# Optimization experiments

Measured on AMD Instinct MI355X. Metric: run time of the kernel, lower is better.

The kernel has to match this reference:

```python
"""One inference step of a hybrid diffusion / flow-matching backbone: DEPTH interleaved layers.

Layer i uses token mixer (i mod 3): 0 = chunked gMLP spatial gating (chunks of 128 positions,
8 head groups), 1 = 2-D neighbourhood attention over the latent grid (min(8, ROWS) x 16 window,
learned 2-D relative position bias, QK-norm) with all context keys joined in one softmax,
2 = short gated convolution y = W_out(B * conv3(C * W_in x)). Every layer is followed by a
squared-ReLU MLP. Every sub-layer is pre-RMSNorm + adaLN (shift, scale, gate from SiLU(cond)
through a per-layer linear map); latent tokens use cond = c, context tokens use cond = c_ctx.
Context tokens read only context tokens; latent tokens read latents plus (in attention layers)
all context keys, taken from the cache in the denoising group.

Inputs:
  x_prompt (BATCH, SEQ, D_MODEL)               context tokens of new requests (group i)
  x_sample (DEC_BATCH, DEC_SEQ, D_MODEL)       noisy latent tokens (group ii), grid width GRID_W
  cache_k  (DEC_BATCH, N_B, PAST_LEN, N_HEADS, HEAD_DIM)  cached context keys (after QK-norm)
  cache_v  (DEC_BATCH, N_B, PAST_LEN, N_HEADS, HEAD_DIM)  cached context values
  c        (DEC_BATCH, D_MODEL)                conditioning of the denoising requests
  c_ctx    (D_MODEL,)                          learned context modulation vector
  followed by the weights.
Output tuple:
  y_prompt    (BATCH, SEQ, D_MODEL)
  y_sample    (DEC_BATCH, DEC_SEQ, D_MODEL)
  new_cache_k (BATCH, N_B, SEQ, N_HEADS, HEAD_DIM)
  new_cache_v (BATCH, N_B, SEQ, N_HEADS, HEAD_DIM)
"""
import jax
import jax.numpy as jnp
from jax import lax

D_MODEL = 1024
BATCH = 16
SEQ = 256
DEPTH = 4
DEC_BATCH = 8
DEC_SEQ = 1024
PAST_LEN = 512

GRID_W = 64
N_MIX = 3
N_A = (DEPTH + 2) // 3
N_B = (DEPTH + 1) // 3
N_C = DEPTH // 3
CHUNK = 128
A_HALF = 2 * D_MODEL
A_GROUPS = 8
N_HEADS = 16
HEAD_DIM = D_MODEL // N_HEADS
WIN_ROWS_MAX = 8
WIN_COLS = 16
CONV_W = 3
D_FF = 4 * D_MODEL
EPS = 1e-6


def rms_norm(x, g):
    xf = x.astype(jnp.float32)
    y = xf * lax.rsqrt(jnp.mean(xf * xf, axis=-1, keepdims=True) + EPS)
    return (y * g.astype(jnp.float32)).astype(x.dtype)


def modulation(cond, w, b):
    m = jax.nn.silu(cond) @ w + b
    return jnp.split(m[:, None, :], 6, axis=-1)


def modulate(h, shift, scale):
    return h * (1 + scale) + shift


def sq_relu_mlp(h, w1, w2):
    return jnp.square(jax.nn.relu(h @ w1)) @ w2


def chunk_gmlp(h, w_in, v_gain, ws, bs, w_out):
    b, l, _ = h.shape
    z = jax.nn.gelu(h @ w_in)
    u, v = jnp.split(z, 2, axis=-1)
    v = rms_norm(v, v_gain).reshape(b, l // CHUNK, CHUNK, A_GROUPS, A_HALF // A_GROUPS)
    s = jnp.einsum('gpq,bnqgc->bnpgc', ws, v) + bs.T[None, None, :, :, None]
    return (u * s.reshape(b, l, A_HALF)) @ w_out


def short_gated_conv(h, w_in, conv_w, conv_b, w_out):
    bg, cg, xt = jnp.split(h @ w_in, 3, axis=-1)
    z = cg * xt
    zc = lax.conv_general_dilated(z, conv_w[:, None, :], window_strides=(1,), padding=((1, 1),),
                                  dimension_numbers=('NWC', 'WIO', 'NWC'),
                                  feature_group_count=D_MODEL) + conv_b
    return (bg * zc) @ w_out


def qkv_heads(h, w_qkv, q_gain, k_gain):
    b, l, _ = h.shape
    qkv = (h @ w_qkv).reshape(b, l, 3, N_HEADS, HEAD_DIM)
    return rms_norm(qkv[:, :, 0], q_gain), rms_norm(qkv[:, :, 1], k_gain), qkv[:, :, 2]


def context_attention(q, k, v):
    b, l, _, _ = q.shape
    s = jnp.einsum('bqhd,bkhd->bhqk', q, k).astype(jnp.float32) * (HEAD_DIM ** -0.5)
    p = jax.nn.softmax(s, axis=-1).astype(v.dtype)
    return jnp.einsum('bhqk,bkhd->bqhd', p, v).reshape(b, l, D_MODEL)


def neighbourhood_attention(q, k, v, ck, cv, rpb):
    b, l, _, _ = q.shape
    rows = l // GRID_W
    wr = min(WIN_ROWS_MAX, rows)
    r = jnp.arange(rows)
    row_idx = jnp.clip(r - wr // 2, 0, rows - wr)[:, None] + jnp.arange(wr)[None, :]
    col = jnp.arange(GRID_W)
    col_start = jnp.clip(col - WIN_COLS // 2, 0, GRID_W - WIN_COLS)
    col_ok = (col[None, :] >= col_start[:, None]) & (col[None, :] < col_start[:, None] + WIN_COLS)
    rel_r = row_idx - r[:, None] + (WIN_ROWS_MAX - 1)
    rel_c = jnp.clip(col[None, :] - col[:, None] + (WIN_COLS - 1), 0, 2 * WIN_COLS - 2)
    bias = rpb[:, rel_r[:, None, :, None], rel_c[None, :, None, :]]
    bias = jnp.moveaxis(bias, 0, 1).astype(jnp.float32)
    qg = q.reshape(b, rows, GRID_W, N_HEADS, HEAD_DIM)
    k_band = k.reshape(b, rows, GRID_W, N_HEADS, HEAD_DIM)[:, row_idx]
    v_band = v.reshape(b, rows, GRID_W, N_HEADS, HEAD_DIM)[:, row_idx]
    scale = HEAD_DIM ** -0.5
    s_loc = jnp.einsum('brqhd,brikhd->brhqik', qg, k_band).astype(jnp.float32) * scale + bias
    s_loc = jnp.where(col_ok[:, None, :], s_loc, -jnp.inf)
    s_ctx = jnp.einsum('brqhd,bkhd->brhqk', qg, ck).astype(jnp.float32) * scale
    n_loc = wr * GRID_W
    s_all = jnp.concatenate([s_loc.reshape(b, rows, N_HEADS, GRID_W, n_loc), s_ctx], axis=-1)
    p = jax.nn.softmax(s_all, axis=-1).astype(v.dtype)
    p_loc = p[..., :n_loc].reshape(b, rows, N_HEADS, GRID_W, wr, GRID_W)
    o = (jnp.einsum('brhqik,brikhd->brqhd', p_loc, v_band)
         + jnp.einsum('brhqk,bkhd->brqhd', p[..., n_loc:], cv))
    return o.reshape(b, l, D_MODEL)


def setup_inputs(seed: int = 0) -> dict:
    key = jax.random.key(seed)
    ks = jax.random.split(key, 26)
    D = D_MODEL

    def nrm(k, shape, scale):
        return jax.random.normal(k, shape, jnp.float32) * scale

    return {
        'x_prompt': nrm(ks[0], (BATCH, SEQ, D), 1.0),
        'x_sample': nrm(ks[1], (DEC_BATCH, DEC_SEQ, D), 1.0),
        'cache_k': nrm(ks[2], (DEC_BATCH, N_B, PAST_LEN, N_HEADS, HEAD_DIM), 1.0),
        'cache_v': nrm(ks[3], (DEC_BATCH, N_B, PAST_LEN, N_HEADS, HEAD_DIM), 1.0),
        'c': nrm(ks[4], (DEC_BATCH, D), 1.0),
        'c_ctx': nrm(ks[5], (D,), 1.0),
        'norm_g': 1.0 + nrm(ks[6], (DEPTH, 2, D), 0.02),
        'ada_w': nrm(ks[7], (DEPTH, D, 6 * D), D ** -0.5),
        'ada_b': nrm(ks[8], (DEPTH, 6 * D), 0.02),
        'a_w_in': nrm(ks[9], (N_A, D, 2 * A_HALF), D ** -0.5),
        'a_v_gain': 1.0 + nrm(ks[10], (N_A, A_HALF), 0.02),
        'a_ws': nrm(ks[11], (N_A, A_GROUPS, CHUNK, CHUNK), CHUNK ** -0.5),
        'a_bs': 1.0 + nrm(ks[12], (N_A, A_GROUPS, CHUNK), 0.02),
        'a_w_out': nrm(ks[13], (N_A, A_HALF, D), A_HALF ** -0.5),
        'b_w_qkv': nrm(ks[14], (N_B, D, 3 * D), D ** -0.5),
        'b_q_gain': 1.0 + nrm(ks[15], (N_B, HEAD_DIM), 0.02),
        'b_k_gain': 1.0 + nrm(ks[16], (N_B, HEAD_DIM), 0.02),
        'b_rpb': nrm(ks[17], (N_B, N_HEADS, 2 * WIN_ROWS_MAX - 1, 2 * WIN_COLS - 1), 0.1),
        'b_w_o': nrm(ks[18], (N_B, D, D), D ** -0.5),
        'c_w_in': nrm(ks[19], (N_C, D, 3 * D), D ** -0.5),
        'c_conv_w': nrm(ks[20], (N_C, CONV_W, D), CONV_W ** -0.5),
        'c_conv_b': nrm(ks[21], (N_C, D), 0.02),
        'c_w_out': nrm(ks[22], (N_C, D, D), D ** -0.5),
        'ff_w1': nrm(ks[23], (DEPTH, D, D_FF), D ** -0.5),
        'ff_w2': nrm(ks[24], (DEPTH, D_FF, D), D_FF ** -0.5),
    }


def reference(x_prompt, x_sample, cache_k, cache_v, c, c_ctx, norm_g, ada_w, ada_b,
              a_w_in, a_v_gain, a_ws, a_bs, a_w_out,
              b_w_qkv, b_q_gain, b_k_gain, b_rpb, b_w_o,
              c_w_in, c_conv_w, c_conv_b, c_w_out, ff_w1, ff_w2):
    xp, xs = x_prompt, x_sample
    cp = jnp.broadcast_to(c_ctx, (xp.shape[0], c_ctx.shape[0]))
    new_k, new_v = [], []
    for i in range(DEPTH):
        kind, j = i % N_MIX, i // N_MIX
        mp = modulation(cp, ada_w[i], ada_b[i])
        ms = modulation(c, ada_w[i], ada_b[i])
        hp = modulate(rms_norm(xp, norm_g[i, 0]), mp[0], mp[1])
        hs = modulate(rms_norm(xs, norm_g[i, 0]), ms[0], ms[1])
        if kind == 0:
            op = chunk_gmlp(hp, a_w_in[j], a_v_gain[j], a_ws[j], a_bs[j], a_w_out[j])
            os_ = chunk_gmlp(hs, a_w_in[j], a_v_gain[j], a_ws[j], a_bs[j], a_w_out[j])
        elif kind == 1:
            qp, kp, vp = qkv_heads(hp, b_w_qkv[j], b_q_gain[j], b_k_gain[j])
            new_k.append(kp)
            new_v.append(vp)
            op = context_attention(qp, kp, vp) @ b_w_o[j]
            qs, ks_, vs = qkv_heads(hs, b_w_qkv[j], b_q_gain[j], b_k_gain[j])
            os_ = neighbourhood_attention(qs, ks_, vs, cache_k[:, j], cache_v[:, j], b_rpb[j]) @ b_w_o[j]
        else:
            op = short_gated_conv(hp, c_w_in[j], c_conv_w[j], c_conv_b[j], c_w_out[j])
            os_ = short_gated_conv(hs, c_w_in[j], c_conv_w[j], c_conv_b[j], c_w_out[j])
        xp = xp + mp[2] * op
        xs = xs + ms[2] * os_
        hp = modulate(rms_norm(xp, norm_g[i, 1]), mp[3], mp[4])
        hs = modulate(rms_norm(xs, norm_g[i, 1]), ms[3], ms[4])
        xp = xp + mp[5] * sq_relu_mlp(hp, ff_w1[i], ff_w2[i])
        xs = xs + ms[5] * sq_relu_mlp(hs, ff_w1[i], ff_w2[i])
    new_cache_k = jnp.stack(new_k, axis=1)
    new_cache_v = jnp.stack(new_v, axis=1)
    return (xp, xs, new_cache_k, new_cache_v)
```

## Files before the change

kernel.hip:

```cpp
#include <hip/hip_runtime.h>
#include <hip/hip_cooperative_groups.h>
#include <cstdio>
#include <cstdint>
namespace cg = cooperative_groups;

namespace pg8 {
#define PG8_LAS __attribute__((address_space(3)))
typedef unsigned short bf16_t;
typedef short bf16x8 __attribute__((ext_vector_type(8)));
typedef float f32x4 __attribute__((ext_vector_type(4)));
typedef unsigned u32x4 __attribute__((ext_vector_type(4)));
constexpr int BM = 256, BK = 64, HALF = 128, HTB = HALF * BK * 2  , STAGE_BYTES = 8 * HTB, NXCD = 8, WGM = 8;

__host__ __device__ __forceinline__ int lds_byte(int r, int c) { const int st = (r >> 4) * 2 + (c >> 5), rr = r & 15, cc = c & 31, ob = rr * 64 + cc * 2; return st * 1024 + (ob ^ (((ob >> 9) & 1) << 5)); }
__host__ __device__ __forceinline__ void stage_rc(int b, int& R, int& C) { const int st = b / 1024, sb = b % 1024, swz = sb ^ (((sb >> 9) & 1) << 5); R = (st >> 1) * 16 + swz / 64; C = (st & 1) * 32 + (swz % 64) / 2; }
__host__ __device__ __forceinline__ int perm32(int rho) { const int n = rho >> 4, i = rho & 15; return 8 * (i >> 2) + 4 * n + (i & 3); }

struct Unit { int pm, pn; };
struct Gemm { const bf16_t* A; const bf16_t* Bt; int M, N, K; };

struct StaticOrder {
    int nM, nN, nwg, G, c;
    __host__ __device__ void init(int M, int N, int G_, int c_) { nM = M / BM; nN = N / BM; nwg = nM * nN; G = G_; c = c_; }
    __host__ __device__ bool next(int i, Unit& u) const {
// ... 310 lines not shown
}
__device__ __forceinline__ void transpose_item(const float* W, int K, int N, bf16* WT, int mode, LAS float* scr, int item, int lane) {
    const int nblk = N / 32, kb = item / nblk, nb = item % nblk, k0 = 64 * kb, n0 = 32 * nb;
#pragma unroll 8
    for (int i = 0; i < 32; ++i) { const int kk = 2 * i + (lane >> 5); scr[kk * 33 + (lane & 31)] = W[(size_t)(k0 + kk) * N + n0 + (lane & 31)]; }
    LDS_WAIT(); asm volatile("" ::: "memory");
    const int c = lane & 7; const int r0 = rowmap(mode, n0);
#pragma unroll
    for (int j = 0; j < 4; ++j) { const int n = (lane >> 3) + 8 * j; const LAS float* s = scr + (8 * c) * 33 + n;
        u32x4 o; o.x = cvt_pk_bf16(s[0 * 33], s[1 * 33]); o.y = cvt_pk_bf16(s[2 * 33], s[3 * 33]); o.z = cvt_pk_bf16(s[4 * 33], s[5 * 33]); o.w = cvt_pk_bf16(s[6 * 33], s[7 * 33]);
        *(u32x4*)(WT + (size_t)(r0 + n) * K + k0 + 8 * c) = o; }
    LDS_WAIT(); asm volatile("" ::: "memory");
}
__device__ __forceinline__ void p0_prologue(const Args& a, LAS unsigned char* lds, int tid, int lane, int wave, int G) {
    unsigned char* ws = a.ws;
    if ((int)blockIdx.x < 192) {
        LAS float* sc = (LAS float*)lds;
        LAS float* red = (LAS float*)(lds + 40960);
        for (int e = tid; e < NCOND * D; e += 512) { const int c = e >> 10, k = e & 1023; const float v = (c < 8) ? a.in[I_C][c * D + k] : a.in[I_CCTX][k]; sc[e] = v * __builtin_amdgcn_rcpf(1.0f + __builtin_amdgcn_exp2f(-LOG2E * v)); }
        __syncthreads();
        const int item = blockIdx.x, l = item / 48, n0 = (item % 48) * 128;
        const float* W = a.in[I_ADAW] + (size_t)l * D * MODW + n0 + 2 * lane;
        float acc0[NCOND], acc1[NCOND];
#pragma unroll
        for (int c = 0; c < NCOND; ++c) { acc0[c] = 0.f; acc1[c] = 0.f; }
        const int kbeg = wave * 128;
#pragma unroll 2
        for (int k = kbeg; k < kbeg + 128; k += 4) {
            const f32x2 w0 = *(const f32x2*)(W + (size_t)k * MODW), w1 = *(const f32x2*)(W + (size_t)(k + 1) * MODW), w2 = *(const f32x2*)(W + (size_t)(k + 2) * MODW), w3 = *(const f32x2*)(W + (size_t)(k + 3) * MODW);
#pragma unroll
            for (int c = 0; c < NCOND; ++c) { const f32x4 s = *(const LAS f32x4*)(sc + c * D + k);
                acc0[c] += s[0] * w0[0] + s[1] * w1[0] + s[2] * w2[0] + s[3] * w3[0]; acc1[c] += s[0] * w0[1] + s[1] * w1[1] + s[2] * w2[1] + s[3] * w3[1]; }
        }
#pragma unroll
        for (int c = 0; c < NCOND; ++c) { *(LAS f32x2*)(red + (wave * NCOND + c) * 128 + 2 * lane) = (f32x2){acc0[c], acc1[c]}; }
        __syncthreads();
        float* mod = (float*)(ws + WS_MOD);
        for (int e = tid; e < NCOND * 128; e += 512) { const int c = e >> 7, n = e & 127; float s = a.in[I_ADAB][l * MODW + n0 + n];
#pragma unroll
            for (int w = 0; w < 8; ++w) s += red[(w * NCOND + c) * 128 + n];
            mod[(size_t)(l * NCOND + c) * MODW + n0 + n] = s; }
        __syncthreads();
    }
    LAS float* scr = (LAS float*)(lds + wave * 16384);
    const int gw = blockIdx.x * 8 + wave, NGW = G * 8;
    constexpr int NIT = 28672;
    for (int it = gw; it < NIT; it += NGW) {
        int r = it;
#define TR(cnt, W, K, N, WT, mode) if (r < (cnt)) { transpose_item((W), (K), (N), (WT), (mode), scr, r, lane); continue; } r -= (cnt);
        TR(2048, a.in[I_AWIN], D, 4096, (bf16*)(ws + WS_WA_IN), 0)
        TR(2048, a.in[I_AWIN] + (size_t)D * 4096, D, 4096, (bf16*)(ws + WS_WA_IN + 8 * MiB), 0)
        TR(1024, a.in[I_AWOUT], AH, D, (bf16*)(ws + WS_WA_OUT), 0)
        TR(1024, a.in[I_AWOUT] + (size_t)AH * D, AH, D, (bf16*)(ws + WS_WA_OUT + 4 * MiB), 0)
        TR(1536, a.in[I_BWQKV], D, 3072, (bf16*)(ws + WS_WB_QKV), 1)
        TR(512, a.in[I_BWO], D, D, (bf16*)(ws + WS_WB_O), 0)
        TR(1536, a.in[I_CWIN], D, 3072, (bf16*)(ws + WS_WC_IN), 2)
        TR(512, a.in[I_CWOUT], D, D, (bf16*)(ws + WS_WC_OUT), 0)
        { const int l = r >> 11; if (l < 4) { transpose_item(a.in[I_FW1] + (size_t)l * D * FF, D, FF, (bf16*)(ws + WS_WF1 + (size_t)l * 8 * MiB), 0, scr, r & 2047, lane); continue; } r -= 8192; }
        { const int l = r >> 11; if (l < 4) { transpose_item(a.in[I_FW2] + (size_t)l * D * FF, FF, D, (bf16*)(ws + WS_WF2 + (size_t)l * 8 * MiB), 0, scr, r & 2047, lane); continue; } r -= 8192; }
        { const int b = r >> 8; transpose_item(a.in[I_CV] + (size_t)b * 512 * D, 512, D, (bf16*)(ws + WS_CVT) + (size_t)b * D * 512, 0, scr, r & 255, lane); }
#undef TR
    }
    { const f32x4* src = (const f32x4*)a.in[I_CK]; u32x4* dst = (u32x4*)(ws + WS_CKB);
      for (int e = blockIdx.x * 512 + tid; e < 8 * 512 * D / 8; e += G * 512) { const f32x4 v0 = src[2 * e], v1 = src[2 * e + 1];
          u32x4 w; w.x = cvt_pk_bf16(v0[0], v0[1]); w.y = cvt_pk_bf16(v0[2], v0[3]); w.z = cvt_pk_bf16(v1[0], v1[1]); w.w = cvt_pk_bf16(v1[2], v1[3]); dst[e] = w; } }
}
__device__ __forceinline__ void norm_phase(const Args& a, int l, int which, bool first, int lane, int wave, int G) {
    const float* g = a.in[I_NORMG] + (size_t)(l * 2 + which) * D;
    const float* mod = (const float*)(a.ws + WS_MOD) + (size_t)l * NCOND * MODW + which * 3 * D;
    bf16* H = (bf16*)(a.ws + WS_H);
    f32x4 gv[4];
#pragma unroll
    for (int j = 0; j < 4; ++j) gv[j] = *((const f32x4*)g + lane + 64 * j);
    for (int m = blockIdx.x * 8 + wave; m < T; m += G * 8) {
        const float* xr = first ? (m < TP ? a.in[I_XP] + (size_t)m * D : a.in[I_XS] + (size_t)(m - TP) * D) : a.out + (size_t)m * D;
        const float* mp = mod + (size_t)cond_of_row(m) * MODW;
        f32x4 v[4]; float s = 0.f;
#pragma unroll
        for (int j = 0; j < 4; ++j) { v[j] = *((const f32x4*)xr + lane + 64 * j); s += (v[j][0] * v[j][0] + v[j][1] * v[j][1]) + (v[j][2] * v[j][2] + v[j][3] * v[j][3]); }
        if (first) {
#pragma unroll
            for (int j = 0; j < 4; ++j) *((f32x4*)(a.out + (size_t)m * D) + lane + 64 * j) = v[j]; }
        const float rstd = __builtin_amdgcn_rsqf(wave_sum(s) * (1.0f / D) + EPS);
        u32x2* o8 = (u32x2*)(H + (size_t)m * D) + lane;
#pragma unroll
        for (int j = 0; j < 4; ++j) { const f32x4 sh = *((const f32x4*)mp + lane + 64 * j), scl = *((const f32x4*)(mp + D) + lane + 64 * j);
            const f32x4 y = (v[j] * rstd * gv[j]) * (scl + 1.0f) + sh;
            u32x2 w; w.x = cvt_pk_bf16(y[0], y[1]); w.y = cvt_pk_bf16(y[2], y[3]); o8[64 * j] = w; }
    }
}
#define MFMA32(a, b, c) __builtin_amdgcn_mfma_f32_32x32x16_bf16((a), (b), (c), 0, 0, 0)
__device__ __forceinline__ void gating_phase(const Args& a, int j, LAS unsigned char* lds, int tid, int lane, int wave, int G) {
    const bf16* U = (const bf16*)(a.ws + WS_BUF1); const bf16* VT = U + (size_t)T * AH; bf16* Aout = (bf16*)(a.ws + WS_BUF2);
    const float* part = (const float*)(a.ws + WS_PART);
    const float* wsm = a.in[I_AWS] + (size_t)j * 8 * 128 * 128; const float* bsm = a.in[I_ABS] + (size_t)j * 8 * 128; const float* gain = a.in[I_AVG] + (size_t)j * AH;
    LAS unsigned char* Al = lds;
    LAS float* rq = (LAS float*)(lds + 36864);
    LAS float* bsl = (LAS float*)(lds + 36864 + 512);
    const int l31 = lane & 31, hf = lane >> 5;
    for (int unit = blockIdx.x; unit < 768; unit += G) {
        const int chunk = unit >> 3, g = unit & 7, t0 = chunk * 128;
        if (tid < 128) { const f32x4* pp = (const f32x4*)(part + (size_t)(t0 + tid) * 16); const f32x4 p0 = pp[0], p1 = pp[1], p2 = pp[2], p3 = pp[3];
            const float s = ((p0[0] + p0[1]) + (p0[2] + p0[3])) + ((p1[0] + p1[1]) + (p1[2] + p1[3])) + ((p2[0] + p2[1]) + (p2[2] + p2[3])) + ((p3[0] + p3[1]) + (p3[2] + p3[3]));
            rq[tid] = __builtin_amdgcn_rsqf(s * (1.0f / AH) + EPS); bsl[tid] = bsm[g * 128 + tid]; }
        __syncthreads();
        { const int p = tid >> 2, q0 = (tid & 3) * 32; const float* src = wsm + ((size_t)g * 128 + p) * 128 + q0;
#pragma unroll
          for (int c = 0; c < 4; ++c) { const f32x4 w0 = *(const f32x4*)(src + 8 * c), w1 = *(const f32x4*)(src + 8 * c + 4); const f32x4 r0 = *(const LAS f32x4*)(rq + q0 + 8 * c), r1 = *(const LAS f32x4*)(rq + q0 + 8 * c + 4);
              u32x4 w; w.x = cvt_pk_bf16(w0[0] * r0[0], w0[1] * r0[1]); w.y = cvt_pk_bf16(w0[2] * r0[2], w0[3] * r0[3]); w.z = cvt_pk_bf16(w1[0] * r1[0], w1[1] * r1[1]); w.w = cvt_pk_bf16(w1[2] * r1[2], w1[3] * r1[3]);
              *(LAS u32x4*)(Al + p * 272 + (q0 + 8 * c) * 2) = w; } }
        __syncthreads();
        const int ch = g * 256 + wave * 32 + l31;
        const bf16* vp = VT + (size_t)ch * T + t0 + 8 * hf;
        bf16x8 bfr[8];
#pragma unroll
        for (int ks = 0; ks < 8; ++ks) bfr[ks] = *(const bf16x8*)(vp + 16 * ks);
        f32x16 acc[4];
#pragma unroll
        for (int mt = 0; mt < 4; ++mt) {
#pragma unroll
            for (int i = 0; i < 16; ++i) acc[mt][i] = 0.f;
#pragma unroll
            for (int ks = 0; ks < 8; ++ks) { const bf16x8 af = *(const LAS bf16x8*)(Al + (32 * mt + l31) * 272 + (16 * ks + 8 * hf) * 2); acc[mt] = MFMA32(af, bfr[ks], acc[mt]); }
        }
        const float gn = gain[ch];
#pragma unroll
        for (int mt = 0; mt < 4; ++mt)
#pragma unroll
            for (int i = 0; i < 16; ++i) { const int p = 32 * mt + 8 * (i >> 2) + 4 * hf + (i & 3); const size_t off = (size_t)(t0 + p) * AH + ch;
                const float s = acc[mt][i] * gn + bsl[p]; const float uu = bf2f(U[off]);
                Aout[off] = (bf16)(cvt_pk_bf16(uu * s, 0.f) & 0xffffu); }
        __syncthreads();
    }
}
__device__ __forceinline__ void conv_phase(const Args& a, int j, int lane, int wave, int G) {
    const bf16* BG = (const bf16*)(a.ws + WS_BUF1); const bf16* Z = BG + (size_t)T * D; bf16* A2 = (bf16*)(a.ws + WS_BUF2);
    const float* cw = a.in[I_CCW] + (size_t)j * 3 * D; const float* cb = a.in[I_CCB] + (size_t)j * D;
    for (int m = blockIdx.x * 8 + wave; m < T; m += G * 8) {
        const int tpos = m < TP ? (m & 255) : ((m - TP) & 1023), L = m < TP ? 256 : 1024;
        const bool hasp = tpos > 0, hasn = tpos < L - 1;
#pragma unroll
        for (int hh = 0; hh < 2; ++hh) { const int ch = 8 * lane + 512 * hh;
            const bf16x8 zc = *(const bf16x8*)(Z + (size_t)m * D + ch), bgv = *(const bf16x8*)(BG + (size_t)m * D + ch);
            bf16x8 zp = zc, zn = zc; if (hasp) zp = *(const bf16x8*)(Z + (size_t)(m - 1) * D + ch); if (hasn) zn = *(const bf16x8*)(Z + (size_t)(m + 1) * D + ch);
            float r[8];
#pragma unroll
            for (int e = 0; e < 8; ++e) { float v = cb[ch + e] + bf2f((unsigned short)zc[e]) * cw[D + ch + e];
                if (hasp) v += bf2f((unsigned short)zp[e]) * cw[ch + e]; if (hasn) v += bf2f((unsigned short)zn[e]) * cw[2 * D + ch + e];
                r[e] = v * bf2f((unsigned short)bgv[e]); }
            u32x4 w; w.x = cvt_pk_bf16(r[0], r[1]); w.y = cvt_pk_bf16(r[2], r[3]); w.z = cvt_pk_bf16(r[4], r[5]); w.w = cvt_pk_bf16(r[6], r[7]);
            *(u32x4*)(A2 + (size_t)m * D + ch) = w; }
    }
}
template <bool LOCAL>
__device__ __forceinline__ void attn_tile(const bf16x8 (&qf)[4], const bf16* kp, const bf16* vp, size_t vpitch, f32x16& o0, f32x16& o1, float& mrun, float& lsum,
                                          const LAS float* rp, int ck0, int cq, int cs) {
    const bf16x8 k0 = *(const bf16x8*)(kp), k1 = *(const bf16x8*)(kp + 16), k2 = *(const bf16x8*)(kp + 32), k3 = *(const bf16x8*)(kp + 48);
    const bf16* vp1 = vp + 32 * vpitch;
    const s16x4 a00 = *(const s16x4*)(vp), a01 = *(const s16x4*)(vp + 8), a02 = *(const s16x4*)(vp + 16), a03 = *(const s16x4*)(vp + 24);
    const s16x4 a10 = *(const s16x4*)(vp1), a11 = *(const s16x4*)(vp1 + 8), a12 = *(const s16x4*)(vp1 + 16), a13 = *(const s16x4*)(vp1 + 24);
    f32x16 s;
#pragma unroll
    for (int i = 0; i < 16; ++i) s[i] = 0.f;
    s = MFMA32(k0, qf[0], s); s = MFMA32(k1, qf[1], s); s = MFMA32(k2, qf[2], s); s = MFMA32(k3, qf[3], s);
    if (LOCAL) {
#pragma unroll
        for (int i = 0; i < 16; ++i) { const int ck = ck0 + 8 * (i >> 2) + (i & 3); const bool ok = (ck >= cs) && (ck < cs + 16);
            int idx = ck - cq + 15; idx = idx < 0 ? 0 : (idx > 30 ? 30 : idx);
            s[i] = ok ? s[i] + rp[idx] : -INFINITY; }
    }
    float mx = s[0];
#pragma unroll
    for (int i = 1; i < 16; ++i) mx = fmaxf(mx, s[i]);
    mx = fmaxf(mx, __shfl_xor(mx, 32));
    const float mn = fmaxf(mrun, mx), sc = __builtin_amdgcn_exp2f(mrun - mn); mrun = mn;
    float ps = 0.f;
#pragma unroll
    for (int i = 0; i < 16; ++i) { s[i] = __builtin_amdgcn_exp2f(s[i] - mn); ps += s[i]; }
    lsum = lsum * sc + ps; o0 *= sc; o1 *= sc;
    bf16x8 pb0, pb1;
    { u32x4 w; w.x = cvt_pk_bf16(s[0], s[1]); w.y = cvt_pk_bf16(s[2], s[3]); w.z = cvt_pk_bf16(s[4], s[5]); w.w = cvt_pk_bf16(s[6], s[7]); pb0 = __builtin_bit_cast(bf16x8, w);
      w.x = cvt_pk_bf16(s[8], s[9]); w.y = cvt_pk_bf16(s[10], s[11]); w.z = cvt_pk_bf16(s[12], s[13]); w.w = cvt_pk_bf16(s[14], s[15]); pb1 = __builtin_bit_cast(bf16x8, w); }
    o0 = MFMA32(__builtin_shufflevector(a00, a01, 0, 1, 2, 3, 4, 5, 6, 7), pb0, o0); o0 = MFMA32(__builtin_shufflevector(a02, a03, 0, 1, 2, 3, 4, 5, 6, 7), pb1, o0);
    o1 = MFMA32(__builtin_shufflevector(a10, a11, 0, 1, 2, 3, 4, 5, 6, 7), pb0, o1); o1 = MFMA32(__builtin_shufflevector(a12, a13, 0, 1, 2, 3, 4, 5, 6, 7), pb1, o1);
}
__device__ __forceinline__ void attn_phase(const Args& a, LAS unsigned char* lds, int tid, int lane, int wave, int G) {
    const bf16* Q = (const bf16*)(a.ws + WS_BUF1); const bf16* Kb = Q + (size_t)T * D; const bf16* VT = Kb + (size_t)T * D;
    const bf16* CKB = (const bf16*)(a.ws + WS_CKB); const bf16* CVT = (const bf16*)(a.ws + WS_CVT);
    bf16* O = (bf16*)(a.ws + WS_BUF2);
    LAS float* rpl = (LAS float*)lds;
    const int l31 = lane & 31, hf = lane >> 5;
    { float* nck = a.out + (size_t)T * D; float* ncv = nck + (size_t)TP * D;
      for (int e = blockIdx.x * 512 + tid; e < TP * D / 8; e += G * 512) { const bf16x8 v = *((const bf16x8*)Kb + e); f32x4 lo, hi;
#pragma unroll
          for (int i = 0; i < 4; ++i) { lo[i] = bf2f((unsigned short)v[i]); hi[i] = bf2f((unsigned short)v[4 + i]); }
          *((f32x4*)nck + 2 * e) = lo; *((f32x4*)nck + 2 * e + 1) = hi; }
      LAS float* scr = (LAS float*)(lds + 2048 + wave * 8704);
      for (int item = blockIdx.x * 8 + wave; item < 2048; item += G * 8) { const int ch0 = (item >> 6) * 32, tok0 = (item & 63) * 64;
#pragma unroll 4
          for (int i = 0; i < 16; ++i) { const int cr = 2 * i + hf; const unsigned w = *(const unsigned*)(VT + (size_t)(ch0 + cr) * T + tok0 + 2 * l31);
              scr[(2 * l31) * 33 + cr] = __uint_as_float(w << 16); scr[(2 * l31 + 1) * 33 + cr] = __uint_as_float(w & 0xffff0000u); }
          LDS_WAIT(); asm volatile("" ::: "memory");
#pragma unroll 4
          for (int i = 0; i < 32; ++i) { const int tr = 2 * i + hf; ncv[(size_t)(tok0 + tr) * D + ch0 + l31] = scr[tr * 33 + l31]; }
          LDS_WAIT(); asm volatile("" ::: "memory"); } }
    for (int unit = blockIdx.x; unit < 768; unit += G) {
        int qrow, h;
        f32x16 o0, o1;
#pragma unroll
        for (int i = 0; i < 16; ++i) { o0[i] = 0.f; o1[i] = 0.f; }
        float mrun = -1e30f, lsum = 0.f;
        bf16x8 qf[4];
        if (unit < 512) {
            const int b = unit >> 6; h = (unit >> 2) & 15; const int r = 4 * (unit & 3) + (wave >> 1), half = wave & 1;
            __syncthreads();
            if (tid < 465) rpl[tid] = a.in[I_RPB][h * 465 + tid] * LOG2E;
            __syncthreads();
            const int tb = TP + b * 1024;
            qrow = tb + r * 64 + 32 * half + l31;
            const bf16* qp = Q + (size_t)qrow * D + h * 64 + 8 * hf;
#pragma unroll
            for (int ks = 0; ks < 4; ++ks) qf[ks] = *(const bf16x8*)(qp + 16 * ks);
            const bf16* kp = CKB + ((size_t)b * 512 + l31) * D + h * 64 + 8 * hf;
            const bf16* vp = CVT + ((size_t)b * D + h * 64 + l31) * 512 + 4 * hf;
            for (int t = 0; t < 16; ++t) attn_tile<false>(qf, kp + (size_t)t * 32 * D, vp + t * 32, 512, o0, o1, mrun, lsum, rpl, 0, 0, 0);
            int start = r - 4; start = start < 0 ? 0 : (start > 8 ? 8 : start);
            const int cq = 32 * half + l31; int cs = cq - 8; cs = cs < 0 ? 0 : (cs > 48 ? 48 : cs);
            for (int t = 0; t < 16; ++t) { const int rr = start + (t >> 1), kh = t & 1; const int tok0 = tb + rr * 64 + 32 * kh;
                attn_tile<true>(qf, Kb + (size_t)(tok0 + l31) * D + h * 64 + 8 * hf, VT + (size_t)(h * 64 + l31) * T + tok0 + 4 * hf, T, o0, o1, mrun, lsum, rpl + (rr - r + 7) * 31, 32 * kh + 4 * hf, cq, cs); }
        } else {
            const int b = (unit - 512) >> 4; h = (unit - 512) & 15;
            qrow = b * 256 + 32 * wave + l31;
            const bf16* qp = Q + (size_t)qrow * D + h * 64 + 8 * hf;
#pragma unroll
            for (int ks = 0; ks < 4; ++ks) qf[ks] = *(const bf16x8*)(qp + 16 * ks);
            for (int t = 0; t < 8; ++t) { const int tok0 = b * 256 + 32 * t;
                attn_tile<false>(qf, Kb + (size_t)(tok0 + l31) * D + h * 64 + 8 * hf, VT + (size_t)(h * 64 + l31) * T + tok0 + 4 * hf, T, o0, o1, mrun, lsum, rpl, 0, 0, 0); }
        }
        const float inv = 1.0f / (lsum + __shfl_xor(lsum, 32));
        bf16* op = O + (size_t)qrow * D + h * 64 + 4 * hf;
#pragma unroll
        for (int b4 = 0; b4 < 4; ++b4) {
            u32x2 w; w.x = cvt_pk_bf16(o0[4 * b4] * inv, o0[4 * b4 + 1] * inv); w.y = cvt_pk_bf16(o0[4 * b4 + 2] * inv, o0[4 * b4 + 3] * inv); *(u32x2*)(op + 8 * b4) = w;
            w.x = cvt_pk_bf16(o1[4 * b4] * inv, o1[4 * b4 + 1] * inv); w.y = cvt_pk_bf16(o1[4 * b4 + 2] * inv, o1[4 * b4 + 3] * inv); *(u32x2*)(op + 32 + 8 * b4) = w; }
    }
}
#define XB_TMO      128
#define XB_XCNT(j)  (256  + 64 * (j))
#define XB_XSUB(j)  (1280 + 64 * (j))
#define XB_XGEN(j)  (2304 + 64 * (j))
#define XB_TOP      3328
#define XB_TOPGEN   3392
#define XCD_BAR_WORDS 3456
#define XB_SPIN_CAP (1u << 18)

__device__ __forceinline__ unsigned xb_ld(unsigned* p)              { return __hip_atomic_load(p, __ATOMIC_RELAXED, __HIP_MEMORY_SCOPE_AGENT); }
__device__ __forceinline__ unsigned xb_add(unsigned* p, unsigned v) { return __hip_atomic_fetch_add(p, v, __ATOMIC_RELAXED, __HIP_MEMORY_SCOPE_AGENT); }
__device__ __forceinline__ unsigned xb_xcc_id() { return (unsigned)__builtin_amdgcn_s_getreg((3 << 11) | 20) & 0xFu; }
#define XB_SPIN(cond, bar) do { unsigned _sp = 0; while (cond) { __builtin_amdgcn_s_sleep(1); \
    if ((++_sp & 255u) == 0u) { if (xb_ld(&(bar)[XB_TMO])) break; if (_sp > XB_SPIN_CAP) { atomicAdd(&(bar)[XB_TMO], 1u); break; } } } } while (0)

struct XcdBarrier {
    unsigned* bar; unsigned x;
    volatile LAS unsigned* st;
};

__device__ __forceinline__ XcdBarrier xcd_barrier_post(unsigned* bar, volatile LAS unsigned* st) {
    XcdBarrier b; b.bar = bar; b.x = xb_xcc_id(); b.st = st;
    if (threadIdx.x == 0) (void)xb_add(&bar[XB_XCNT(b.x)], 1u);
    return b;
}
__device__ __forceinline__ void xcd_barrier_complete(unsigned* bar, unsigned x, unsigned& nloc, unsigned& nx) {
    const unsigned G = gridDim.x * gridDim.y * gridDim.z;
    unsigned sum, cnt, mine, sp = 0u;
    for (;;) {
        sum = 0u; cnt = 0u; mine = 0u;
#pragma unroll
        for (unsigned j = 0; j < 16; ++j) { const unsigned c = xb_ld(&bar[XB_XCNT(j)]); sum += c; cnt += (c > 0u) ? 1u : 0u; mine = (j == x) ? c : mine; }
        if (sum == G) break;
        __builtin_amdgcn_s_sleep(1);
        if ((++sp & 255u) == 0u) { if (xb_ld(&bar[XB_TMO])) break; if (sp > XB_SPIN_CAP) { atomicAdd(&bar[XB_TMO], 1u); break; } }
    }
    nloc = mine > 0u ? mine : 1u; nx = cnt > 0u ? cnt : 1u;
}

__device__ __forceinline__ void xcd_barrier(const XcdBarrier& b) {
    asm volatile("s_waitcnt vmcnt(0)" ::: "memory");
    __syncthreads();
    if (threadIdx.x == 0) {
        unsigned* bar = b.bar;
        __builtin_amdgcn_s_waitcnt(0);
        unsigned nloc = b.st[0], nx = b.st[1];
        if (nloc == 0u) { xcd_barrier_complete(bar, b.x, nloc, nx); b.st[0] = nloc; b.st[1] = nx; }
        const unsigned old = xb_add(&bar[XB_XSUB(b.x)], 1u);
        const unsigned gen = old / nloc;
        if (old + 1u == (gen + 1u) * nloc) {
            __builtin_amdgcn_fence(__ATOMIC_RELEASE, "agent");
            asm volatile("s_waitcnt vmcnt(0)" ::: "memory");
            const unsigned og = xb_add(&bar[XB_TOP], 1u);
            const unsigned tg = og / nx;
            if (og + 1u == (tg + 1u) * nx) xb_add(&bar[XB_TOPGEN], 1u);
            else XB_SPIN(xb_ld(&bar[XB_TOPGEN]) == tg, bar);
            __builtin_amdgcn_fence(__ATOMIC_ACQUIRE, "agent");
            xb_add(&bar[XB_XGEN(b.x)], 1u);
            asm volatile("s_waitcnt vmcnt(0)" ::: "memory");
        } else {
            XB_SPIN(xb_ld(&bar[XB_XGEN(b.x)]) == gen, bar);
            __builtin_amdgcn_fence(__ATOMIC_ACQUIRE, "agent");
            asm volatile("s_waitcnt vmcnt(0)" ::: "memory");
        }
    }
    __syncthreads();
}


struct EpiU {
    static constexpr bool PERM = true, AFTER_DRAIN = false;
    int type; int ldc; bf16* b0; bf16* b1; const float* f0; const float* f1; float* o0;
    __device__ __forceinline__ void operator()(ACC_T, const pg8::Unit& u, int wr_, int wc_, int fr_, int fq_) const {
        int wr = wr_, wc = wc_, fr = fr_, fq = fq_; asm volatile("" : "+s"(wr), "+s"(wc), "+v"(fr), "+v"(fq));
        switch (type) {
            case 0: { EpiAct<1> E{b0, ldc}; E(acc, u, wr, wc, fr, fq); } break;
            case 1: { EpiAct<2> E{b0, ldc}; E(acc, u, wr, wc, fr, fq); } break;
            case 2: { EpiVT E{b0, o0}; E(acc, u, wr, wc, fr, fq); } break;
            case 3: { EpiRes E{o0, f0}; E(acc, u, wr, wc, fr, fq); } break;
            case 4: { EpiQK E{b0, b1, f0, f1, o0}; E(acc, u, wr, wc, fr, fq); } break;
            case 5: { EpiVTattn E{b0, o0}; E(acc, u, wr, wc, fr, fq); } break;
            default: { EpiConvIn E{b0, b1}; E(acc, u, wr, wc, fr, fq); } break;
        }
    }
};
#ifndef DUP
#define DUP 0
#endif
constexpr size_t WS_SCR = 296 * MiB;
#ifndef EN
#define EN 0xffff
#endif
__global__ void __launch_bounds__(512, 2) fwd_kernel(Args a) {
    extern __shared__ __attribute__((aligned(16))) unsigned char lds_raw[];
    LAS unsigned char* lds = (LAS unsigned char*)lds_raw;
    cg::grid_group grid = cg::this_grid();
    const int G = gridDim.x;
    unsigned char* ws = a.ws;
    if (threadIdx.x < 16) ((LAS unsigned*)(lds + 131072 + 64))[threadIdx.x] = 0u;
    if (blockIdx.x == 0) for (int i = threadIdx.x; i < XCD_BAR_WORDS; i += 512) ((unsigned*)(ws + WS_CTL))[i] = 0u;
    __syncthreads();
    XcdBarrier xb; xb.bar = (unsigned*)(ws + WS_CTL); xb.x = 0; xb.st = (volatile LAS unsigned*)(lds + 131072 + 64);
    for (int ph = a.ph_lo; ph < a.ph_hi; ++ph) {
        const int sdup = ph == 0 ? 0 : 1 + (ph - 1) % 7;
        int nrep = ((DUP >> sdup) & 1) ? 2 : 1; asm volatile("" : "+s"(nrep));
#pragma clang loop unroll(disable)
        for (int rep = 0; rep < nrep; ++rep) {
        int tid = threadIdx.x; asm volatile("" : "+v"(tid));
        const int lane = tid & 63, wave = __builtin_amdgcn_readfirstlane(tid >> 6);
        bf16* H = (bf16*)(ws + WS_H); bf16* B1 = (bf16*)(ws + WS_BUF1); bf16* B2 = (bf16*)(ws + WS_BUF2);
        if (ph == 0) { if (EN & 1) p0_prologue(a, lds, tid, lane, wave, G); }
        else {
            const int l = (ph - 1) / 7, s = (ph - 1) % 7, kind = l % 3, j = l / 3;
            const float* modl = (const float*)(ws + WS_MOD) + (size_t)l * NCOND * MODW;
            if (s == 0 || s == 4) { if (EN & 2) norm_phase(a, l, s == 4, ph == 1, lane, wave, G); }
            else if (s == 2) {
                if (kind == 0) { if (EN & 512) gating_phase(a, j, lds, tid, lane, wave, G); }
                else if (kind == 1) { if (EN & 1024) attn_phase(a, lds, tid, lane, wave, G); }
                else { if (EN & 2048) conv_phase(a, j, lane, wave, G); }
            } else if (EN & 4) {
                for (int gi = 0; gi < 2; ++gi) {
                    const bf16* A = H; const bf16* Bt; int M = T, N, K = D, shift = 0; EpiU E{};
                    if (s == 5) { if (gi) break; Bt = (const bf16*)(ws + WS_WF1 + (size_t)l * 8 * MiB); N = FF; E.type = 1; E.b0 = B1; E.ldc = FF; }
                    else if (s == 6) { if (gi) break; A = B1; Bt = (const bf16*)(ws + WS_WF2 + (size_t)l * 8 * MiB); N = D; K = FF; E.type = 3; E.o0 = (nrep == 2 && rep == 0) ? (float*)(ws + WS_SCR) : a.out; E.f0 = modl + 5 * D; }
                    else if (s == 3) { if (gi) break; A = B2; Bt = (const bf16*)(ws + (kind == 0 ? WS_WA_OUT + (size_t)j * 4 * MiB : (kind == 1 ? WS_WB_O : WS_WC_OUT))); N = D; K = kind == 0 ? AH : D; E.type = 3; E.o0 = (nrep == 2 && rep == 0) ? (float*)(ws + WS_SCR) : a.out; E.f0 = modl + 2 * D; }
                    else if (kind == 0) { const bf16* W = (const bf16*)(ws + WS_WA_IN + (size_t)j * 8 * MiB);
                        if (gi == 0) { Bt = W; N = AH; E.type = 0; E.b0 = B1; E.ldc = AH; }
                        else { A = W + (size_t)AH * D; Bt = H; M = AH; N = T; shift = 128; E.type = 2; E.b0 = B1 + (size_t)T * AH; E.o0 = (float*)(ws + WS_PART); } }
                    else if (kind == 1) { const bf16* W = (const bf16*)(ws + WS_WB_QKV);
                        if (gi == 0) { Bt = W; N = 2048; E.type = 4; E.b0 = B1; E.b1 = B1 + (size_t)T * D; E.f0 = a.in[I_BQG] + j * 64; E.f1 = a.in[I_BKG] + j * 64; E.o0 = a.out + (size_t)T * D; }
                        else { A = W + (size_t)2048 * D; Bt = H; M = D; N = T; shift = 128; E.type = 5; E.b0 = B1 + (size_t)2 * T * D; E.o0 = a.out + (size_t)T * D + (size_t)TP * D; } }
                    else { if (gi) break; Bt = (const bf16*)(ws + WS_WC_IN); N = 3072; E.type = 6; E.b0 = B1; E.b1 = B1 + (size_t)T * D; }
                    pg8::Gemm g{A, Bt, M, N, K}; pg8::StaticOrder S; S.init(M, N, G, (int)((blockIdx.x + shift) % G));
                    pg8::gemm_phase<EpiU, pg8::StaticOrder, true, true>(lds, g, S, E);
                }
            }
        }
        }
        if (ph + 1 < a.ph_hi) {
            if (ph == a.ph_lo) { grid.sync(); xb = xcd_barrier_post((unsigned*)(ws + WS_CTL), (volatile LAS unsigned*)(lds + 131072 + 64)); }
            else { xcd_barrier(xb); if (DUP & 256) xcd_barrier(xb); }
        }
    }
}

#ifndef N_LAUNCH_MODE
#define N_LAUNCH_MODE 1
#endif
extern "C" void kernel_launch(void* const* d_in, const int* in_sizes, int n_in, void* d_out, int out_size, void* d_ws, size_t ws_size, hipStream_t stream) {
    static int grid = 0;
    if (grid == 0) {
        if (n_in != 25 || ws_size < WS_END) { fprintf(stderr, "kernel_launch: unexpected n_in %d or ws_size %zu\n", n_in, ws_size); grid = -1; return; }
        int dev = 0, cus = 0, per_cu = 0;
        hipGetDevice(&dev); hipDeviceGetAttribute(&cus, hipDeviceAttributeMultiprocessorCount, dev);
        if (hipFuncSetAttribute((const void*)fwd_kernel, hipFuncAttributeMaxDynamicSharedMemorySize, LDS_BYTES) != hipSuccess) { fprintf(stderr, "kernel_launch: hipFuncSetAttribute failed\n"); grid = -1; return; }
        if (hipOccupancyMaxActiveBlocksPerMultiprocessor(&per_cu, (const void*)fwd_kernel, 512, LDS_BYTES) != hipSuccess || per_cu < 1) { fprintf(stderr, "kernel_launch: occupancy query says %d\n", per_cu); per_cu = 1; }
        (void)hipGetLastError();
        grid = cus * per_cu;
        fprintf(stderr, "kernel_launch: grid %d (cus %d x %d)\n", grid, cus, per_cu);
    }
    if (grid < 0) return;
    Args a{};
    for (int i = 0; i < 25; ++i) a.in[i] = (const float*)d_in[i];
    a.out = (float*)d_out; a.ws = (unsigned char*)d_ws;
#if N_LAUNCH_MODE == 1
    a.ph_lo = 0; a.ph_hi = NPHASE;
    void* args[] = {&a};
    hipError_t e = hipLaunchCooperativeKernel((const void*)fwd_kernel, dim3(grid), dim3(512), args, LDS_BYTES, stream);
    if (e != hipSuccess) fprintf(stderr, "cooperative launch failed: %s (grid %d)\n", hipGetErrorString(e), grid);
#else
    for (int ph = 0; ph < NPHASE; ++ph) { a.ph_lo = ph; a.ph_hi = ph + 1; hipLaunchKernelGGL(fwd_kernel, dim3(grid), dim3(512), LDS_BYTES, stream, a); }
#endif
}
```

Measured before the change: 2.182 ms.

## Stage attention K/V tiles through double-buffered LDS shared across waves

The attention phase now cooperatively loads 64-key K and V^T tiles into padded, double-buffered LDS, with the next tile's global loads issued before the current tile is computed. Previously each wave read K/V straight from global memory per 32-key tile. Each stage now processes 64 keys with two score MFMAs per k-step, and the relative-position bias is gathered into registers up front. The intent is to cut redundant global/L2 traffic, since the 8 waves of a block share keys, and to overlap loads with compute. The cost is a __syncthreads per stage, and the local window now loads the union of rows for the block and skips those outside each wave's window. A DUPK debug macro is also added to restrict phase duplication by layer kind.

```diff
diff --git a/kernel.hip b/kernel.hip
--- a/kernel.hip
+++ b/kernel.hip
@@ -486,37 +486,52 @@
             *(u32x4*)(A2 + (size_t)m * D + ch) = w; }
     }
 }
+constexpr int AT_KP = 144, AT_VP = 136, AT_KB = 64 * AT_KP, AT_STAGE = 64 * AT_KP + 64 * AT_VP, AT_BUF0 = 2048;
 template <bool LOCAL>
-__device__ __forceinline__ void attn_tile(const bf16x8 (&qf)[4], const bf16* kp, const bf16* vp, size_t vpitch, f32x16& o0, f32x16& o1, float& mrun, float& lsum,
-                                          const LAS float* rp, int ck0, int cq, int cs) {
-    const bf16x8 k0 = *(const bf16x8*)(kp), k1 = *(const bf16x8*)(kp + 16), k2 = *(const bf16x8*)(kp + 32), k3 = *(const bf16x8*)(kp + 48);
-    const bf16* vp1 = vp + 32 * vpitch;
-    const s16x4 a00 = *(const s16x4*)(vp), a01 = *(const s16x4*)(vp + 8), a02 = *(const s16x4*)(vp + 16), a03 = *(const s16x4*)(vp + 24);
-    const s16x4 a10 = *(const s16x4*)(vp1), a11 = *(const s16x4*)(vp1 + 8), a12 = *(const s16x4*)(vp1 + 16), a13 = *(const s16x4*)(vp1 + 24);
-    f32x16 s;
-#pragma unroll
-    for (int i = 0; i < 16; ++i) s[i] = 0.f;
-    s = MFMA32(k0, qf[0], s); s = MFMA32(k1, qf[1], s); s = MFMA32(k2, qf[2], s); s = MFMA32(k3, qf[3], s);
+__device__ __forceinline__ void attn_stage(const bf16x8 (&qf)[4], const LAS unsigned char* kl, const LAS unsigned char* vl, f32x16& o0, f32x16& o1, float& mrun, float& lsum,
+                                           const LAS float* rp, int cq, int cs, int l31, int hf) {
+    f32x16 s0, s1;
+#pragma unroll
+    for (int i = 0; i < 16; ++i) { s0[i] = 0.f; s1[i] = 0.f; }
+    const LAS unsigned char* kp = kl + l31 * AT_KP + hf * 16;
+#pragma unroll
+    for (int ks = 0; ks < 4; ++ks) { const bf16x8 ka = *(const LAS bf16x8*)(kp + ks * 32), kb = *(const LAS bf16x8*)(kp + 32 * AT_KP + ks * 32);
+        s0 = MFMA32(ka, qf[ks], s0); s1 = MFMA32(kb, qf[ks], s1); }
     if (LOCAL) {
 #pragma unroll
-        for (int i = 0; i < 16; ++i) { const int ck = ck0 + 8 * (i >> 2) + (i & 3); const bool ok = (ck >= cs) && (ck < cs + 16);
-            int idx = ck - cq + 15; idx = idx < 0 ? 0 : (idx > 30 ? 30 : idx);
-            s[i] = ok ? s[i] + rp[idx] : -INFINITY; }
-    }
-    float mx = s[0];
-#pragma unroll
-    for (int i = 1; i < 16; ++i) mx = fmaxf(mx, s[i]);
+        for (int tl = 0; tl < 2; ++tl) {
+            const int d0 = 32 * tl + 4 * hf - cq + 15, e0 = 32 * tl + 4 * hf - cs;
+            float bias[16];
+#pragma unroll
+            for (int i = 0; i < 16; ++i) { int idx = d0 + 8 * (i >> 2) + (i & 3); idx = idx < 0 ? 0 : (idx > 30 ? 30 : idx); bias[i] = rp[idx]; }
+            asm volatile("" : "+v"(bias[0]), "+v"(bias[1]), "+v"(bias[2]), "+v"(bias[3]), "+v"(bias[4]), "+v"(bias[5]), "+v"(bias[6]), "+v"(bias[7]),
+                              "+v"(bias[8]), "+v"(bias[9]), "+v"(bias[10]), "+v"(bias[11]), "+v"(bias[12]), "+v"(bias[13]), "+v"(bias[14]), "+v"(bias[15]));
+#pragma unroll
+            for (int i = 0; i < 16; ++i) { const bool ok = (unsigned)(e0 + 8 * (i >> 2) + (i & 3)) < 16u;
+                if (tl == 0) s0[i] = ok ? s0[i] + bias[i] : -INFINITY; else s1[i] = ok ? s1[i] + bias[i] : -INFINITY; }
+        }
+    }
+    float mx = fmaxf(s0[0], s1[0]);
+#pragma unroll
+    for (int i = 1; i < 16; ++i) mx = fmaxf(mx, fmaxf(s0[i], s1[i]));
     mx = fmaxf(mx, __shfl_xor(mx, 32));
     const float mn = fmaxf(mrun, mx), sc = __builtin_amdgcn_exp2f(mrun - mn); mrun = mn;
     float ps = 0.f;
 #pragma unroll
-    for (int i = 0; i < 16; ++i) { s[i] = __builtin_amdgcn_exp2f(s[i] - mn); ps += s[i]; }
+    for (int i = 0; i < 16; ++i) { s0[i] = __builtin_amdgcn_exp2f(s0[i] - mn); s1[i] = __builtin_amdgcn_exp2f(s1[i] - mn); ps += s0[i] + s1[i]; }
     lsum = lsum * sc + ps; o0 *= sc; o1 *= sc;
-    bf16x8 pb0, pb1;
-    { u32x4 w; w.x = cvt_pk_bf16(s[0], s[1]); w.y = cvt_pk_bf16(s[2], s[3]); w.z = cvt_pk_bf16(s[4], s[5]); w.w = cvt_pk_bf16(s[6], s[7]); pb0 = __builtin_bit_cast(bf16x8, w);
-      w.x = cvt_pk_bf16(s[8], s[9]); w.y = cvt_pk_bf16(s[10], s[11]); w.z = cvt_pk_bf16(s[12], s[13]); w.w = cvt_pk_bf16(s[14], s[15]); pb1 = __builtin_bit_cast(bf16x8, w); }
-    o0 = MFMA32(__builtin_shufflevector(a00, a01, 0, 1, 2, 3, 4, 5, 6, 7), pb0, o0); o0 = MFMA32(__builtin_shufflevector(a02, a03, 0, 1, 2, 3, 4, 5, 6, 7), pb1, o0);
-    o1 = MFMA32(__builtin_shufflevector(a10, a11, 0, 1, 2, 3, 4, 5, 6, 7), pb0, o1); o1 = MFMA32(__builtin_shufflevector(a12, a13, 0, 1, 2, 3, 4, 5, 6, 7), pb1, o1);
+    bf16x8 pb[4];
+    { u32x4 w; w.x = cvt_pk_bf16(s0[0], s0[1]); w.y = cvt_pk_bf16(s0[2], s0[3]); w.z = cvt_pk_bf16(s0[4], s0[5]); w.w = cvt_pk_bf16(s0[6], s0[7]); pb[0] = __builtin_bit_cast(bf16x8, w);
+      w.x = cvt_pk_bf16(s0[8], s0[9]); w.y = cvt_pk_bf16(s0[10], s0[11]); w.z = cvt_pk_bf16(s0[12], s0[13]); w.w = cvt_pk_bf16(s0[14], s0[15]); pb[1] = __builtin_bit_cast(bf16x8, w);
+      w.x = cvt_pk_bf16(s1[0], s1[1]); w.y = cvt_pk_bf16(s1[2], s1[3]); w.z = cvt_pk_bf16(s1[4], s1[5]); w.w = cvt_pk_bf16(s1[6], s1[7]); pb[2] = __builtin_bit_cast(bf16x8, w);
+      w.x = cvt_pk_bf16(s1[8], s1[9]); w.y = cvt_pk_bf16(s1[10], s1[11]); w.z = cvt_pk_bf16(s1[12], s1[13]); w.w = cvt_pk_bf16(s1[14], s1[15]); pb[3] = __builtin_bit_cast(bf16x8, w); }
+    const LAS unsigned char* vp = vl + l31 * AT_VP + hf * 8;
+#pragma unroll
+    for (int c = 0; c < 4; ++c) {
+        const s16x4 a0 = *(const LAS s16x4*)(vp + c * 32), a1 = *(const LAS s16x4*)(vp + c * 32 + 16);
+        const s16x4 b0 = *(const LAS s16x4*)(vp + 32 * AT_VP + c * 32), b1 = *(const LAS s16x4*)(vp + 32 * AT_VP + c * 32 + 16);
+        o0 = MFMA32(__builtin_shufflevector(a0, a1, 0, 1, 2, 3, 4, 5, 6, 7), pb[c], o0);
+        o1 = MFMA32(__builtin_shufflevector(b0, b1, 0, 1, 2, 3, 4, 5, 6, 7), pb[c], o1); }
 }
 __device__ __forceinline__ void attn_phase(const Args& a, LAS unsigned char* lds, int tid, int lane, int wave, int G) {
     const bf16* Q = (const bf16*)(a.ws + WS_BUF1); const bf16* Kb = Q + (size_t)T * D; const bf16* VT = Kb + (size_t)T * D;
@@ -538,39 +553,45 @@
 #pragma unroll 4
           for (int i = 0; i < 32; ++i) { const int tr = 2 * i + hf; ncv[(size_t)(tok0 + tr) * D + ch0 + l31] = scr[tr * 33 + l31]; }
           LDS_WAIT(); asm volatile("" ::: "memory"); } }
+    const int srow = tid >> 3, schunk = tid & 7;
     for (int unit = blockIdx.x; unit < 768; unit += G) {
-        int qrow, h;
+        int qrow, h, ns, b, r = 0, rlo = 0, tb = 0, cq = 0, cs = 0, start = 0;
+        const bool nat = unit < 512;
         f32x16 o0, o1;
 #pragma unroll
         for (int i = 0; i < 16; ++i) { o0[i] = 0.f; o1[i] = 0.f; }
         float mrun = -1e30f, lsum = 0.f;
+        __syncthreads();
+        if (nat) {
+            b = unit >> 6; h = (unit >> 2) & 15; r = 4 * (unit & 3) + (wave >> 1); const int half = wave & 1;
+            if (tid < 465) rpl[tid] = a.in[I_RPB][h * 465 + tid] * LOG2E;
+            tb = TP + b * 1024; qrow = tb + r * 64 + 32 * half + l31;
+            start = r - 4; start = start < 0 ? 0 : (start > 8 ? 8 : start);
+            cq = 32 * half + l31; cs = cq - 8; cs = cs < 0 ? 0 : (cs > 48 ? 48 : cs);
+            rlo = 4 * (unit & 3) - 4; rlo = rlo < 0 ? 0 : (rlo > 8 ? 8 : rlo); int rhi = 4 * (unit & 3) + 3 - 4; rhi = (rhi < 0 ? 0 : (rhi > 8 ? 8 : rhi)) + 7;
+            ns = 8 + (rhi - rlo + 1);
+        } else { b = (unit - 512) >> 4; h = (unit - 512) & 15; qrow = b * 256 + 32 * wave + l31; ns = 4; }
         bf16x8 qf[4];
-        if (unit < 512) {
-            const int b = unit >> 6; h = (unit >> 2) & 15; const int r = 4 * (unit & 3) + (wave >> 1), half = wave & 1;
+        { const bf16* qp = Q + (size_t)qrow * D + h * 64 + 8 * hf;
+#pragma unroll
+          for (int ks = 0; ks < 4; ++ks) qf[ks] = *(const bf16x8*)(qp + 16 * ks); }
+        u32x4 kr, vr;
+#define AT_ISSUE(st) do { const bf16* ks_; const bf16* vs_; \
+            if (!nat) { ks_ = Kb + (size_t)(b * 256 + 64 * (st) + srow) * D + h * 64 + 8 * schunk; vs_ = VT + (size_t)(h * 64 + srow) * T + b * 256 + 64 * (st) + 8 * schunk; } \
+            else if ((st) < 8) { ks_ = CKB + (size_t)(b * 512 + 64 * (st) + srow) * D + h * 64 + 8 * schunk; vs_ = CVT + (size_t)(b * D + h * 64 + srow) * 512 + 64 * (st) + 8 * schunk; } \
+            else { const int t0_ = tb + (rlo + (st) - 8) * 64; ks_ = Kb + (size_t)(t0_ + srow) * D + h * 64 + 8 * schunk; vs_ = VT + (size_t)(h * 64 + srow) * T + t0_ + 8 * schunk; } \
+            kr = *(const u32x4*)ks_; vr = *(const u32x4*)vs_; } while (0)
+        AT_ISSUE(0);
+        for (int st = 0; st < ns; ++st) {
+            LAS unsigned char* buf = lds + AT_BUF0 + (st & 1) * AT_STAGE;
+            *(LAS u32x4*)(buf + srow * AT_KP + schunk * 16) = kr;
+            *(LAS u32x2*)(buf + AT_KB + srow * AT_VP + schunk * 16) = (u32x2){vr.x, vr.y}; *(LAS u32x2*)(buf + AT_KB + srow * AT_VP + schunk * 16 + 8) = (u32x2){vr.z, vr.w};
+            if (st + 1 < ns) AT_ISSUE(st + 1);
             __syncthreads();
-            if (tid < 465) rpl[tid] = a.in[I_RPB][h * 465 + tid] * LOG2E;
-            __syncthreads();
-            const int tb = TP + b * 1024;
-            qrow = tb + r * 64 + 32 * half + l31;
-            const bf16* qp = Q + (size_t)qrow * D + h * 64 + 8 * hf;
-#pragma unroll
-            for (int ks = 0; ks < 4; ++ks) qf[ks] = *(const bf16x8*)(qp + 16 * ks);
-            const bf16* kp = CKB + ((size_t)b * 512 + l31) * D + h * 64 + 8 * hf;
-            const bf16* vp = CVT + ((size_t)b * D + h * 64 + l31) * 512 + 4 * hf;
-            for (int t = 0; t < 16; ++t) attn_tile<false>(qf, kp + (size_t)t * 32 * D, vp + t * 32, 512, o0, o1, mrun, lsum, rpl, 0, 0, 0);
-            int start = r - 4; start = start < 0 ? 0 : (start > 8 ? 8 : start);
-            const int cq = 32 * half + l31; int cs = cq - 8; cs = cs < 0 ? 0 : (cs > 48 ? 48 : cs);
-            for (int t = 0; t < 16; ++t) { const int rr = start + (t >> 1), kh = t & 1; const int tok0 = tb + rr * 64 + 32 * kh;
-                attn_tile<true>(qf, Kb + (size_t)(tok0 + l31) * D + h * 64 + 8 * hf, VT + (size_t)(h * 64 + l31) * T + tok0 + 4 * hf, T, o0, o1, mrun, lsum, rpl + (rr - r + 7) * 31, 32 * kh + 4 * hf, cq, cs); }
-        } else {
-            const int b = (unit - 512) >> 4; h = (unit - 512) & 15;
-            qrow = b * 256 + 32 * wave + l31;
-            const bf16* qp = Q + (size_t)qrow * D + h * 64 + 8 * hf;
-#pragma unroll
-            for (int ks = 0; ks < 4; ++ks) qf[ks] = *(const bf16x8*)(qp + 16 * ks);
-            for (int t = 0; t < 8; ++t) { const int tok0 = b * 256 + 32 * t;
-                attn_tile<false>(qf, Kb + (size_t)(tok0 + l31) * D + h * 64 + 8 * hf, VT + (size_t)(h * 64 + l31) * T + tok0 + 4 * hf, T, o0, o1, mrun, lsum, rpl, 0, 0, 0); }
-        }
+            if (!nat || st < 8) attn_stage<false>(qf, buf, buf + AT_KB, o0, o1, mrun, lsum, rpl, 0, 0, l31, hf);
+            else { const int rr = rlo + st - 8; if (rr >= start && rr < start + 8) attn_stage<true>(qf, buf, buf + AT_KB, o0, o1, mrun, lsum, rpl + (rr - r + 7) * 31, cq, cs, l31, hf); }
+        }
+#undef AT_ISSUE
         const float inv = 1.0f / (lsum + __shfl_xor(lsum, 32));
         bf16* op = O + (size_t)qrow * D + h * 64 + 4 * hf;
 #pragma unroll
@@ -667,6 +688,9 @@
 #ifndef DUP
 #define DUP 0
 #endif
+#ifndef DUPK
+#define DUPK 7
+#endif
 constexpr size_t WS_SCR = 296 * MiB;
 #ifndef EN
 #define EN 0xffff
@@ -683,7 +707,7 @@
     XcdBarrier xb; xb.bar = (unsigned*)(ws + WS_CTL); xb.x = 0; xb.st = (volatile LAS unsigned*)(lds + 131072 + 64);
     for (int ph = a.ph_lo; ph < a.ph_hi; ++ph) {
         const int sdup = ph == 0 ? 0 : 1 + (ph - 1) % 7;
-        int nrep = ((DUP >> sdup) & 1) ? 2 : 1; asm volatile("" : "+s"(nrep));
+        int nrep = (((DUP >> sdup) & 1) && ((DUPK >> (ph == 0 ? 0 : ((ph - 1) / 7) % 3)) & 1)) ? 2 : 1; asm volatile("" : "+s"(nrep));
 #pragma clang loop unroll(disable)
         for (int rep = 0; rep < nrep; ++rep) {
         int tid = threadIdx.x; asm volatile("" : "+v"(tid));
```

New measurement: 2.065 ms. -5.4%, faster.
